# Kernel tuning notes

Measured on AMD Instinct MI355X. Metric: run time of the kernel, lower is better.

Reference implementation:

```python
import math
import jax, jax.numpy as jnp
from jax import lax
import numpy as np

D_MODEL = 1024
BATCH = 4
SEQ = 4096
DEPTH = 4

N_MIXERS = 2
N_NSA_LAYERS = (DEPTH + 1) // 2
N_DIFF_LAYERS = DEPTH // 2
HEAD_DIM = 64
ROPE_DIM = HEAD_DIM // 4
ROPE_THETA = 500000.0
NSA_HEADS = D_MODEL // HEAD_DIM
NSA_GROUPS = 4
NSA_HPG = NSA_HEADS // NSA_GROUPS
CMP_BLOCK = 32
CMP_STRIDE = 16
CMP_HIDDEN = 2 * HEAD_DIM
SEL_BLOCK = 64
SEL_TOPK = 16
WINDOW = 512
NSA_Q_CHUNK = 64
NSA_Q_W = NSA_HEADS * HEAD_DIM
NSA_KV_W = NSA_GROUPS * HEAD_DIM
NSA_IN = NSA_Q_W + 6 * NSA_KV_W + 3 * NSA_HEADS
DIFF_HEADS = D_MODEL // (2 * HEAD_DIM)
DIFF_V_DIM = 2 * HEAD_DIM
DIFF_W = DIFF_HEADS * 2 * HEAD_DIM
DIFF_IN = 3 * DIFF_W
ATT_BLOCK = 128
D_FF = 4 * D_MODEL
EPS = 1e-6
NEG_INF = -1e30
SEL_FORCE = 1e6


def rms_norm(x, g):
    xf = x.astype(jnp.float32)
    y = xf * lax.rsqrt(jnp.mean(xf * xf, axis=-1, keepdims=True) + EPS)
    return (y * g.astype(jnp.float32)).astype(x.dtype)


def rope_tables(positions):
    inv = ROPE_THETA ** (-jnp.arange(0, ROPE_DIM, 2, dtype=jnp.float32) / ROPE_DIM)
    ang = positions.astype(jnp.float32)[..., None] * inv
    return jnp.cos(ang), jnp.sin(ang)


def apply_partial_rope(x, cos, sin):
    half = ROPE_DIM // 2
    shape = cos.shape[:2] + (1,) * (x.ndim - 3) + cos.shape[-1:]
    c = cos.reshape(shape)
    s = sin.reshape(shape)
    x1 = x[..., :half].astype(jnp.float32)
    x2 = x[..., half:ROPE_DIM].astype(jnp.float32)
    rot = jnp.concatenate([x1 * c - x2 * s, x2 * c + x1 * s], axis=-1).astype(x.dtype)
    return jnp.concatenate([rot, x[..., ROPE_DIM:]], axis=-1)


def masked_softmax(s, mask):
    return jax.nn.softmax(jnp.where(mask, s, NEG_INF), axis=-1) * mask


def compress_blocks(blk, pe, w1, w2):
    B, NC = blk.shape[:2]
    z = (blk + pe[:, None, :]).transpose(0, 1, 3, 2, 4).reshape(B, NC, NSA_GROUPS, CMP_BLOCK * HEAD_DIM)
    return jax.nn.silu(z @ w1) @ w2


def nsa_mixer(h, cos, sin, w_in, b_gate, q_gain, k_gain, pe_k, w_ck1, w_ck2, pe_v, w_cv1, w_cv2, w_out):
    B, S, _ = h.shape
    G, HPG, dh = NSA_GROUPS, NSA_HPG, HEAD_DIM
    scale = 1.0 / math.sqrt(dh)
    sizes = [NSA_Q_W] + [NSA_KV_W] * 6 + [3 * NSA_HEADS]
    q, kc, vc, ks, vs, kw, vw, gl = jnp.split(h @ w_in, list(np.cumsum(sizes)[:-1]), axis=-1)
    q = rms_norm(q.reshape(B, S, NSA_HEADS, dh), q_gain)
    q_rot = apply_partial_rope(q, cos, sin)
    q_cmp = q.reshape(B, S, G, HPG, dh).transpose(0, 2, 3, 1, 4)
    q_rot = q_rot.reshape(B, S, G, HPG, dh).transpose(0, 2, 3, 1, 4)
    gates = jax.nn.sigmoid(gl.astype(jnp.float32) + b_gate.astype(jnp.float32)).reshape(B, S, NSA_HEADS, 3)

    n_cmp = (S - CMP_BLOCK) // CMP_STRIDE + 1
    idx = jnp.arange(n_cmp)[:, None] * CMP_STRIDE + jnp.arange(CMP_BLOCK)[None, :]
    kc = kc.reshape(B, S, G, dh)
    vc = vc.reshape(B, S, G, dh)
    k_cmp = rms_norm(compress_blocks(kc[:, idx], pe_k, w_ck1, w_ck2), k_gain[0]).transpose(0, 2, 1, 3)
    v_cmp = compress_blocks(vc[:, idx], pe_v, w_cv1, w_cv2).transpose(0, 2, 1, 3)
    cmp_start = jnp.arange(n_cmp) * CMP_STRIDE
    cmp_end = cmp_start + CMP_BLOCK - 1
    n_sel = S // SEL_BLOCK
    top_n = min(SEL_TOPK, n_sel)
    sel_start = jnp.arange(n_sel) * SEL_BLOCK
    overlap = ((cmp_start[:, None] <= sel_start[None, :] + SEL_BLOCK - 1)
               & (cmp_end[:, None] >= sel_start[None, :])).astype(jnp.float32)

    ks = apply_partial_rope(rms_norm(ks.reshape(B, S, G, dh), k_gain[1]), cos, sin)
    ks_blk = ks.transpose(0, 2, 1, 3).reshape(B, G, n_sel, SEL_BLOCK, dh)
    vs_blk = vs.reshape(B, S, G, dh).transpose(0, 2, 1, 3).reshape(B, G, n_sel, SEL_BLOCK, dh)
    kw = apply_partial_rope(rms_norm(kw.reshape(B, S, G, dh), k_gain[2]), cos, sin)
    pad = ((0, 0), (0, 0), (WINDOW, 0), (0, 0))
    kw_pad = jnp.pad(kw.transpose(0, 2, 1, 3), pad)
    vw_pad = jnp.pad(vw.reshape(B, S, G, dh).transpose(0, 2, 1, 3), pad)
    b_idx = jnp.arange(B)[:, None, None, None]
    g_idx = jnp.arange(G)[None, :, None, None]
    blk_ids = jnp.arange(n_sel)
    QC = NSA_Q_CHUNK

    def chunk(ci):
        s0 = ci * QC
        t = s0 + jnp.arange(QC)
        qc_ = lax.dynamic_slice_in_dim(q_cmp, s0, QC, axis=3)
        qr_ = lax.dynamic_slice_in_dim(q_rot, s0, QC, axis=3)
        sc = jnp.einsum('bghqd,bgcd->bghqc', qc_, k_cmp).astype(jnp.float32) * scale
        pc = masked_softmax(sc, cmp_end[None, :] <= t[:, None])
        o_cmp = jnp.einsum('bghqc,bgcd->bghqd', pc.astype(v_cmp.dtype), v_cmp)
        imp = jnp.einsum('bghqc,cs->bgqs', pc, overlap)
        bt = (t // SEL_BLOCK)[:, None]
        valid = blk_ids[None, :] <= bt
        forced = (blk_ids[None, :] == 0) | (blk_ids[None, :] == bt) | (blk_ids[None, :] == bt - 1)
        imp = jnp.where(forced, SEL_FORCE, jnp.where(valid, imp, -1.0))
        _, sel = lax.top_k(imp, top_n)
        kg = ks_blk[b_idx, g_idx, sel]
        vg = vs_blk[b_idx, g_idx, sel]
        ss = jnp.einsum('bghqd,bgqnld->bghqnl', qr_, kg).astype(jnp.float32) * scale
        tok = sel[..., None] * SEL_BLOCK + jnp.arange(SEL_BLOCK)
        ms = (tok <= t[:, None, None])[:, :, None]
        shp = ss.shape
        ps = masked_softmax(ss.reshape(shp[:4] + (top_n * SEL_BLOCK,)),
                            ms.reshape(ms.shape[:4] + (top_n * SEL_BLOCK,))).reshape(shp)
        o_sel = jnp.einsum('bghqnl,bgqnld->bghqd', ps.astype(vg.dtype), vg)
        kw_ = lax.dynamic_slice_in_dim(kw_pad, s0, WINDOW + QC, axis=2)
        vw_ = lax.dynamic_slice_in_dim(vw_pad, s0, WINDOW + QC, axis=2)
        kpos = s0 - WINDOW + jnp.arange(WINDOW + QC)
        mw = (kpos[None, :] <= t[:, None]) & (kpos[None, :] > t[:, None] - WINDOW) & (kpos[None, :] >= 0)
        sw = jnp.einsum('bghqd,bgkd->bghqk', qr_, kw_).astype(jnp.float32) * scale
        o_win = jnp.einsum('bghqk,bgkd->bghqd', masked_softmax(sw, mw).astype(vw_.dtype), vw_)
        g = lax.dynamic_slice_in_dim(gates, s0, QC, axis=1)
        g = g.reshape(B, QC, G, HPG, 3).transpose(0, 2, 3, 1, 4).astype(o_win.dtype)
        o = g[..., 0:1] * o_cmp + g[..., 1:2] * o_sel + g[..., 2:3] * o_win
        return o.transpose(0, 3, 1, 2, 4).reshape(B, QC, NSA_Q_W)

    outs = lax.map(chunk, jnp.arange(S // QC))
    return outs.transpose(1, 0, 2, 3).reshape(B, S, NSA_Q_W) @ w_out


def diff_mixer(h, cos, sin, layer_depth, w_in, q_gain, k_gain, lq1, lk1, lq2, lk2, subln_g, w_out):
    B, S, _ = h.shape
    dh = HEAD_DIM
    scale = 1.0 / math.sqrt(dh)
    q, k, v = jnp.split(h @ w_in, [DIFF_W, 2 * DIFF_W], axis=-1)
    q = apply_partial_rope(rms_norm(q.reshape(B, S, DIFF_HEADS, 2, dh), q_gain), cos, sin)
    k = apply_partial_rope(rms_norm(k.reshape(B, S, DIFF_HEADS, 2, dh), k_gain), cos, sin)
    q = q.transpose(0, 2, 3, 1, 4)
    k = k.transpose(0, 2, 3, 1, 4)
    v = v.reshape(B, S, DIFF_HEADS, DIFF_V_DIM).transpose(0, 2, 1, 3)
    lam_init = 0.8 - 0.6 * math.exp(-0.3 * (layer_depth - 1))
    lam = (jnp.exp(jnp.sum(lq1.astype(jnp.float32) * lk1.astype(jnp.float32)))
           - jnp.exp(jnp.sum(lq2.astype(jnp.float32) * lk2.astype(jnp.float32))) + lam_init)
    kpos = jnp.arange(S)

    def block(bi):
        s0 = bi * ATT_BLOCK
        qb = lax.dynamic_slice_in_dim(q, s0, ATT_BLOCK, axis=3)
        s = jnp.einsum('bhcqd,bhckd->bhcqk', qb, k).astype(jnp.float32) * scale
        t = s0 + jnp.arange(ATT_BLOCK)
        p = masked_softmax(s, kpos[None, :] <= t[:, None])
        a = p[:, :, 0] - lam * p[:, :, 1]
        o = jnp.einsum('bhqk,bhkd->bhqd', a.astype(v.dtype), v)
        o = rms_norm(o, subln_g) * (1.0 - lam_init)
        return o.transpose(0, 2, 1, 3).reshape(B, ATT_BLOCK, DIFF_W)

    outs = lax.map(block, jnp.arange(S // ATT_BLOCK))
    return outs.transpose(1, 0, 2, 3).reshape(B, S, DIFF_W) @ w_out


def setup_inputs(seed: int = 0) -> dict:
    key = jax.random.key(seed)
    ks = iter(jax.random.split(key, 32))
    D = D_MODEL

    def nrm(shape, scale):
        return jax.random.normal(next(ks), shape, jnp.float32) * scale

    def gain(shape):
        return 1.0 + nrm(shape, 0.02)

    x = nrm((BATCH, SEQ, D), 1.0)
    c = nrm((BATCH, D), 1.0)
    offsets = jax.random.randint(next(ks), (BATCH, 1), 0, 1024, dtype=jnp.int32)
    positions = (offsets + jnp.arange(SEQ, dtype=jnp.int32)[None, :]).astype(jnp.int32)
    NL, NDF = N_NSA_LAYERS, N_DIFF_LAYERS
    return {
        'x': x, 'c': c, 'positions': positions,
        'ln_mix_g': gain((DEPTH, D)), 'ln_mlp_g': gain((DEPTH, D)),
        'w_ada': nrm((DEPTH, D, 6 * D), D ** -0.5), 'b_ada': nrm((DEPTH, 6 * D), 0.01),
        'w_mlp_in': nrm((DEPTH, D, D_FF), D ** -0.5), 'w_mlp_out': nrm((DEPTH, D_FF, D), D_FF ** -0.5),
        'nsa_w_in': nrm((NL, D, NSA_IN), D ** -0.5), 'nsa_b_gate': nrm((NL, 3 * NSA_HEADS), 0.01),
        'nsa_q_gain': gain((NL, HEAD_DIM)), 'nsa_k_gain': gain((NL, 3, HEAD_DIM)),
        'nsa_pe_k': nrm((NL, CMP_BLOCK, HEAD_DIM), 0.1),
        'nsa_w_ck1': nrm((NL, CMP_BLOCK * HEAD_DIM, CMP_HIDDEN), (CMP_BLOCK * HEAD_DIM) ** -0.5),
        'nsa_w_ck2': nrm((NL, CMP_HIDDEN, HEAD_DIM), CMP_HIDDEN ** -0.5),
        'nsa_pe_v': nrm((NL, CMP_BLOCK, HEAD_DIM), 0.1),
        'nsa_w_cv1': nrm((NL, CMP_BLOCK * HEAD_DIM, CMP_HIDDEN), (CMP_BLOCK * HEAD_DIM) ** -0.5),
        'nsa_w_cv2': nrm((NL, CMP_HIDDEN, HEAD_DIM), CMP_HIDDEN ** -0.5),
        'nsa_w_out': nrm((NL, NSA_Q_W, D), NSA_Q_W ** -0.5),
        'diff_w_in': nrm((NDF, D, DIFF_IN), D ** -0.5),
        'diff_q_gain': gain((NDF, HEAD_DIM)), 'diff_k_gain': gain((NDF, HEAD_DIM)),
        'diff_lq1': nrm((NDF, HEAD_DIM), 0.1), 'diff_lk1': nrm((NDF, HEAD_DIM), 0.1),
        'diff_lq2': nrm((NDF, HEAD_DIM), 0.1), 'diff_lk2': nrm((NDF, HEAD_DIM), 0.1),
        'diff_subln_g': gain((NDF, DIFF_V_DIM)),
        'diff_w_out': nrm((NDF, DIFF_W, D), DIFF_W ** -0.5),
    }


def reference(x, c, positions, ln_mix_g, ln_mlp_g, w_ada, b_ada, w_mlp_in, w_mlp_out,
              nsa_w_in, nsa_b_gate, nsa_q_gain, nsa_k_gain, nsa_pe_k, nsa_w_ck1, nsa_w_ck2,
              nsa_pe_v, nsa_w_cv1, nsa_w_cv2, nsa_w_out,
              diff_w_in, diff_q_gain, diff_k_gain, diff_lq1, diff_lk1, diff_lq2, diff_lk2,
              diff_subln_g, diff_w_out):
# ... rest of the reference not shown
```

## Files before the change

kernel.hip:

```cpp
#include <hip/hip_runtime.h>
#include <hip/hip_cooperative_groups.h>
#include <hip/hip_bf16.h>
#include <cstdio>
#include <cstdint>
#include <cstring>
#include <utility>
namespace cg = cooperative_groups;

typedef unsigned short bf16_t;
typedef unsigned long long u64;

constexpr int D = 1024, NB = 4, S = 4096, T = NB * S, DFF = 4096;
constexpr int NSA_IN = 2608, NSA_P = 2816, DIFF_IN = 3072;
constexpr float EPS = 1e-6f;
constexpr float C2 = 0.125f * 1.4426950408889634f;
constexpr int NTHR = 512;
constexpr int LDS_BYTES = 147456;

constexpr size_t MiB = 1u << 20;
constexpr size_t WS_CTL = 0, CTL_ZERO_BYTES = 1 * MiB;
constexpr int CW_BAR = 4096;
constexpr int MISC_OFF = LDS_BYTES - 64;
constexpr size_t WS_MOD = 1 * MiB;
constexpr size_t WS_ROPE = 2 * MiB;
constexpr size_t WS_SMALL = 3 * MiB;
constexpr size_t WS_WT = 4 * MiB;
constexpr size_t WT_LAYER = 24 * MiB, WT_OUT = 6 * MiB, WT_MI = 8 * MiB, WT_MO = 16 * MiB;
constexpr size_t WS_W1T = 100 * MiB;
constexpr size_t WS_H = 104 * MiB;
constexpr size_t WS_PROJ = 136 * MiB;
constexpr size_t WS_ATT = 232 * MiB;
constexpr size_t WS_OC = 328 * MiB;
constexpr size_t WS_KCMP = 360 * MiB;
constexpr size_t WS_VCMP = 361 * MiB;
constexpr size_t WS_SEL = 362 * MiB;
constexpr size_t WS_HID = 136 * MiB;
constexpr size_t WS_END = 364 * MiB;

struct Params {
  const float* x; const float* c; const int* pos; const float* ln_mix_g; const float* ln_mlp_g;
  const float* w_ada; const float* b_ada; const float* w_mlp_in; const float* w_mlp_out;
  const float* nsa_w_in; const float* nsa_b_gate; const float* nsa_q_gain; const float* nsa_k_gain;
  const float* nsa_pe_k; const float* nsa_w_ck1; const float* nsa_w_ck2; const float* nsa_pe_v; const float* nsa_w_cv1; const float* nsa_w_cv2; const float* nsa_w_out;
  const float* diff_w_in; const float* diff_q_gain; const float* diff_k_gain; const float* diff_lq1; const float* diff_lk1; const float* diff_lq2; const float* diff_lk2; const float* diff_subln_g; const float* diff_w_out;
  float* out; unsigned char* ws; int ph_lo, ph_hi;
};

typedef __attribute__((address_space(4))) const unsigned char* kptr_t;
template <class Tp> __device__ __forceinline__ Tp karg_load(unsigned off) {
  asm volatile("" : "+s"(off));
  kptr_t kp = (kptr_t)__builtin_amdgcn_kernarg_segment_ptr();
  return *(const __attribute__((address_space(4))) Tp*)(kp + off);
}
__device__ __forceinline__ int tid_() { int t = (int)threadIdx.x; asm volatile("" : "+v"(t)); return t; }
__device__ __forceinline__ int bid_() { int t = (int)blockIdx.x; asm volatile("" : "+s"(t)); return t; }
__device__ __forceinline__ int gdim_() { int t = (int)gridDim.x; asm volatile("" : "+s"(t)); return t; }
#define P(m) karg_load<decltype(Params::m)>((unsigned)offsetof(Params, m))
__device__ __forceinline__ float bf2f(unsigned v) { return __uint_as_float(v << 16); }
__device__ __forceinline__ unsigned f2bf(float f) { unsigned u = __float_as_uint(f); return (u + 0x7fffu + ((u >> 16) & 1u)) >> 16; }
__device__ __forceinline__ unsigned pk2(float lo, float hi) { return f2bf(lo) | (f2bf(hi) << 16); }
__device__ __forceinline__ void unpack8(const uint4 v, float* f) {
  f[0] = bf2f(v.x & 0xffffu); f[1] = bf2f(v.x >> 16); f[2] = bf2f(v.y & 0xffffu); f[3] = bf2f(v.y >> 16);
  f[4] = bf2f(v.z & 0xffffu); f[5] = bf2f(v.z >> 16); f[6] = bf2f(v.w & 0xffffu); f[7] = bf2f(v.w >> 16);
}
__device__ __forceinline__ uint4 pack8(const float* f) { uint4 v; v.x = pk2(f[0], f[1]); v.y = pk2(f[2], f[3]); v.z = pk2(f[4], f[5]); v.w = pk2(f[6], f[7]); return v; }
__device__ __forceinline__ float wave_sum(float v) {
#pragma unroll
  for (int o = 1; o < 64; o <<= 1) v += __shfl_xor(v, o);
  return v;
}
__device__ __forceinline__ float lam_init_of(int j) { return j == 0 ? 0.35550906759096934f : 0.5560582041556406f; }

namespace pg8 {
#define PG8_LAS __attribute__((address_space(3)))
typedef unsigned short bf16_t;
typedef short bf16x8 __attribute__((ext_vector_type(8)));
typedef float f32x4 __attribute__((ext_vector_type(4)));
typedef unsigned u32x4 __attribute__((ext_vector_type(4)));
constexpr int BM = 256, BK = 64, HALF = 128, HTB = HALF * BK * 2  , STAGE_BYTES = 8 * HTB, NXCD = 8, WGM = 8;

__host__ __device__ __forceinline__ int lds_byte(int r, int c) { const int st = (r >> 4) * 2 + (c >> 5), rr = r & 15, cc = c & 31, ob = rr * 64 + cc * 2; return st * 1024 + (ob ^ (((ob >> 9) & 1) << 5)); }
__host__ __device__ __forceinline__ void stage_rc(int b, int& R, int& C) { const int st = b / 1024, sb = b % 1024, swz = sb ^ (((sb >> 9) & 1) << 5); R = (st >> 1) * 16 + swz / 64; C = (st & 1) * 32 + (swz % 64) / 2; }
__host__ __device__ __forceinline__ int perm32(int rho) { const int n = rho >> 4, i = rho & 15; return 8 * (i >> 2) + 4 * n + (i & 3); }

struct Unit { int pm, pn; };
struct Gemm { const bf16_t* A; const bf16_t* Bt; int M, N, K; };

struct StaticOrder {
    int nM, nN, nwg, G, c;
    __host__ __device__ void init(int M, int N, int G_, int c_) { nM = M / BM; nN = N / BM; nwg = nM * nN; G = G_; c = c_; }
    __host__ __device__ bool next(int i, Unit& u) const {
        const long L = (long)i * G + c; if (L >= nwg) return false;
        int wgid = (int)L; { const int q = nwg / NXCD, r = nwg % NXCD, xcd = wgid % NXCD, off = wgid / NXCD; wgid = (xcd < r ? xcd * (q + 1) : r * (q + 1) + (xcd - r) * q) + off; }
        const int nig = WGM * nN, gid = wgid / nig, fm = gid * WGM, gsz = (nM - fm) < WGM ? (nM - fm) : WGM;
        u.pm = fm + ((wgid % nig) % gsz); u.pn = (wgid % nig) / gsz; return true;
    }
    __device__ __forceinline__ void a_ready(const Unit&) const {}
    __device__ __forceinline__ void done(const Unit&) const {}
};


__device__ __forceinline__ unsigned cvt_pk_bf16(float lo, float hi) { unsigned r; asm volatile("v_cvt_pk_bf16_f32 %0, %1, %2" : "=v"(r) : "v"(lo), "v"(hi)); return r; }
template <int ACT  > struct EpiBf16 {
    static constexpr bool PERM = true, AFTER_DRAIN = false;
    bf16_t* O; int ldc;
    __device__ __forceinline__ void operator()(const f32x4 (&acc)[2][2][4][2], const Unit& u, int wr, int wc, int fr, int fq) const {
        const int row0 = u.pm * BM + wr * 64 + fr; const int col0 = u.pn * BM + wc * 32 + 8 * fq;
#pragma unroll
        for (int ai = 0; ai < 2; ++ai)
#pragma unroll
            for (int m = 0; m < 4; ++m) { bf16_t* rowp = O + (size_t)(row0 + ai * HALF + m * 16) * ldc + col0;
#pragma unroll
                for (int bj = 0; bj < 2; ++bj) { f32x4 v0 = acc[ai][bj][m][0], v1 = acc[ai][bj][m][1];
                    if (ACT == 2) {
#pragma unroll
                        for (int e = 0; e < 4; ++e) { float a = v0[e] > 0.f ? v0[e] : 0.f; v0[e] = a * a; float b = v1[e] > 0.f ? v1[e] : 0.f; v1[e] = b * b; } }
                    u32x4 w; w.x = cvt_pk_bf16(v0[0], v0[1]); w.y = cvt_pk_bf16(v0[2], v0[3]); w.z = cvt_pk_bf16(v1[0], v1[1]); w.w = cvt_pk_bf16(v1[2], v1[3]);
                    *(u32x4*)(rowp + bj * HALF) = w; } }
    }
};
struct EpiResid {
    static constexpr bool PERM = false, AFTER_DRAIN = false;
    const float* xin; float* xout; const float* gate;
    __device__ __forceinline__ void operator()(const f32x4 (&acc)[2][2][4][2], const Unit& u, int wr, int wc, int fr, int fq) const {
        const int col0 = u.pn * BM + wc * 32 + 4 * fq; const int b = (u.pm * BM) >> 12;
        f32x4 gv[2][2];
#pragma unroll
        for (int bj = 0; bj < 2; ++bj)
#pragma unroll
            for (int n = 0; n < 2; ++n) gv[bj][n] = *(const f32x4*)(gate + (size_t)b * 6144 + col0 + bj * HALF + n * 16);
#pragma unroll
        for (int ai = 0; ai < 2; ++ai)
#pragma unroll
            for (int m = 0; m < 4; ++m) { const size_t off = (size_t)(u.pm * BM + ai * HALF + wr * 64 + m * 16 + fr) * 1024 + col0;
#pragma unroll
                for (int bj = 0; bj < 2; ++bj)
#pragma unroll
                    for (int n = 0; n < 2; ++n) { const f32x4 xi = *(const f32x4*)(xin + off + bj * HALF + n * 16); *(f32x4*)(xout + off + bj * HALF + n * 16) = xi + gv[bj][n] * acc[ai][bj][m][n]; }
                if (m & 1) asm volatile("" ::: "memory"); }
    }
};

template <class Epi, class Sched, bool ALIGN_EPI = false, bool SP2 = false>
__device__ __forceinline__ void gemm_phase(PG8_LAS unsigned char* lds, const Gemm g, const Sched& S, const Epi& E) {
    const int tid = tid_(), wid = __builtin_amdgcn_readfirstlane(tid >> 6), lane = tid & 63, wr = wid >> 2, wc = wid & 3, fr = lane & 15, fq = lane >> 4;
    const int K = g.K, nt = K / BK;
    unsigned voffA[2], voffB[2];
#pragma unroll
    for (int i = 0; i < 2; ++i) { int R, C; stage_rc(tid * 16 + i * 8192, R, C); const int Rb = Epi::PERM ? ((R & ~31) + perm32(R & 31)) : R;
        voffA[i] = (unsigned)(R * K + C) * 2u; voffB[i] = (unsigned)(Rb * K + C) * 2u; }
    const size_t kstep = (size_t)(BK * 2);
    const size_t hstep = (size_t)HALF * K * 2;
    const size_t tstep = 2 * hstep;
    const unsigned ldsw = (unsigned)wid * 1024u;
    const int aoff = lds_byte(wr * 64 + fr, fq * 8), boff = lds_byte(wc * 32 + fr, fq * 8);
#define PG8_SA(b, h) (((b) * 2 + (h)) * HTB)
#define PG8_SB(b, h) ((4 + (b) * 2 + (h)) * HTB)
#define PG8_STAGE(bufoff, gbase, voff) do { _Pragma("unroll") for (int _i = 0; _i < 2; ++_i) \
        __builtin_amdgcn_global_load_lds((const unsigned*)((const char*)(gbase) + (voff)[_i]), (PG8_LAS unsigned*)(lds + (bufoff) + ldsw + _i * 8192), 16, 0, 0); } while (0)
#define PG8_LDA(dst, b, h) do { _Pragma("unroll") for (int m = 0; m < 4; ++m) _Pragma("unroll") for (int k = 0; k < 2; ++k) dst[m][k] = *(const PG8_LAS bf16x8*)(lds + PG8_SA(b, h) + aoff + m * 2048 + k * 1024); } while (0)
#define PG8_LDB(dst, b, h) do { _Pragma("unroll") for (int n = 0; n < 2; ++n) _Pragma("unroll") for (int k = 0; k < 2; ++k) dst[n][k] = *(const PG8_LAS bf16x8*)(lds + PG8_SB(b, h) + boff + n * 2048 + k * 1024); } while (0)
#define PG8_MMA(ai, bj, At, Bt) do { __builtin_amdgcn_s_setprio(1); _Pragma("unroll") for (int m = 0; m < 4; ++m) _Pragma("unroll") for (int n = 0; n < 2; ++n) _Pragma("unroll") for (int k = 0; k < 2; ++k) \
        acc[ai][bj][m][n] = __builtin_amdgcn_mfma_f32_16x16x32_bf16(Bt[n][k], At[m][k], acc[ai][bj][m][n], 0, 0, 0); __builtin_amdgcn_s_setprio(0); } while (0)
#define PG8_WAIT_V(n) asm volatile("s_waitcnt vmcnt(" #n ")" ::: "memory")
#define PG8_WAIT_L(n) asm volatile("s_waitcnt lgkmcnt(" #n ")" ::: "memory")
#define PG8_BAR __builtin_amdgcn_s_barrier()
#define PG8_SCHED __builtin_amdgcn_sched_barrier(0)
    Unit cur, nxt; int ui = 0;
    if (!S.next(0, cur)) return;
    f32x4 acc[2][2][4][2];
// ... 660 lines not shown
  }
}

template <int DV, int MODE>
__device__ __forceinline__ void attn_naive_unit(int b, int qc, const bf16_t* Qp, int ldq, const bf16_t* Kp, const bf16_t* Vp, int ldkv, bf16_t* Op, int ldo, const u64* selmask, unsigned char* lds) {
  constexpr int DVS = DV / 8;
  float* Ks = (float*)lds;
  float* Vs = Ks + 64 * 64;
  const int tid = tid_(), qi = tid & 63, sl = tid >> 6;
  const int qabs = qc * 64 + qi;
  const size_t rowq = (size_t)b * S + qabs;
  float q[64];
#pragma unroll
  for (int i = 0; i < 8; ++i) unpack8(*(const uint4*)(Qp + rowq * ldq + i * 8), q + i * 8);
  float m = -INFINITY, l = 0.f, o[DVS];
#pragma unroll
  for (int i = 0; i < DVS; ++i) o[i] = 0.f;
  u64 msk = 0ull; if (MODE == 1) msk = selmask[qabs];
  const int t_lo = (MODE == 2) ? (qc > 8 ? qc - 8 : 0) : 0;
  for (int tt = t_lo; tt <= qc; ++tt) {
    __syncthreads();
    { const int key = tid >> 3, ch = tid & 7; float f[8];
      unpack8(*(const uint4*)(Kp + ((size_t)b * S + tt * 64 + key) * ldkv + ch * 8), f);
#pragma unroll
      for (int i = 0; i < 8; ++i) Ks[key * 64 + ch * 8 + i] = f[i];
#pragma unroll
      for (int r = 0; r < DV / 64; ++r) {
        unpack8(*(const uint4*)(Vp + ((size_t)b * S + tt * 64 + key) * ldkv + r * 64 + ch * 8), f);
#pragma unroll
        for (int i = 0; i < 8; ++i) Vs[key * DV + r * 64 + ch * 8 + i] = f[i];
      } }
    __syncthreads();
    const bool tile_on = (MODE == 1) ? (((msk >> tt) & 1ull) != 0ull) : true;
    if (tile_on) {
      for (int jk = 0; jk < 64; ++jk) {
        const int key = tt * 64 + jk;
        bool valid = key <= qabs; if (MODE == 2) valid = valid && (key > qabs - 512);
        if (valid) {
          float s = 0.f;
#pragma unroll
          for (int d = 0; d < 64; d += 4) { const float4 kk = *(const float4*)(Ks + jk * 64 + d); s += q[d] * kk.x + q[d + 1] * kk.y + q[d + 2] * kk.z + q[d + 3] * kk.w; }
          const float mn = fmaxf(m, s); const float sc = exp2f(m - mn), pp = exp2f(s - mn);
          l = l * sc + pp;
#pragma unroll
          for (int i = 0; i < DVS; ++i) o[i] = o[i] * sc + pp * Vs[jk * DV + sl * DVS + i];
          m = mn;
        }
      }
    }
  }
  const float inv = l > 0.f ? 1.0f / l : 0.f;
  bf16_t* op = Op + rowq * ldo + sl * DVS;
  if (DVS == 8) { float r[8];
#pragma unroll
    for (int i = 0; i < 8; ++i) r[i] = o[i] * inv;
    *(uint4*)op = pack8(r);
  } else {
#pragma unroll
    for (int h2 = 0; h2 < DVS / 8; ++h2) { float r[8];
#pragma unroll
      for (int i = 0; i < 8; ++i) r[i] = o[h2 * 8 + i] * inv;
      *(uint4*)(op + h2 * 8) = pack8(r); }
  }
}

__device__ __forceinline__ void ph_attn_diff(unsigned char* lds) {
  const bf16_t* PROJ = (const bf16_t*)(P(ws) + WS_PROJ); bf16_t* ATT = (bf16_t*)(P(ws) + WS_ATT);
  const int NU = NB * 64 * 16;
  for (int u = bid_(); u < NU; u += gdim_()) {
    const int vh = u & 15, qc = 63 - ((u >> 4) & 63), b = u >> 10;
    const int h8 = vh >> 1, c = vh & 1;
    attn_naive_unit<128, 0>(b, qc, PROJ + vh * 64, DIFF_IN, PROJ + 1024 + vh * 64, PROJ + 2048 + h8 * 128, DIFF_IN, ATT + c * 1024 + h8 * 128, 2048, nullptr, lds);
  }
}
__device__ __forceinline__ void ph_attn_sel(unsigned char* lds) {
  const bf16_t* PROJ = (const bf16_t*)(P(ws) + WS_PROJ); bf16_t* OSEL = (bf16_t*)(P(ws) + WS_ATT + 32 * MiB);
  const u64* SEL = (const u64*)(P(ws) + WS_SEL);
  const int NU = NB * 64 * 16;
  for (int u = bid_(); u < NU; u += gdim_()) {
    const int hd = u & 15, qc = 63 - ((u >> 4) & 63), b = u >> 10, g = hd >> 2;
    attn_naive_unit<64, 1>(b, qc, PROJ + hd * 64, NSA_P, PROJ + 1536 + g * 64, PROJ + 1792 + g * 64, NSA_P, OSEL + hd * 64, D, SEL + (size_t)(b * 4 + g) * S, lds);
  }
}
__device__ __forceinline__ void ph_attn_win(unsigned char* lds) {
  const bf16_t* PROJ = (const bf16_t*)(P(ws) + WS_PROJ); bf16_t* OWIN = (bf16_t*)(P(ws) + WS_ATT + 64 * MiB);
  const int NU = NB * 64 * 16;
  for (int u = bid_(); u < NU; u += gdim_()) {
    const int hd = u & 15, qc = (u >> 4) & 63, b = u >> 10, g = hd >> 2;
    attn_naive_unit<64, 2>(b, qc, PROJ + hd * 64, NSA_P, PROJ + 2048 + g * 64, PROJ + 2304 + g * 64, NSA_P, OWIN + hd * 64, D, nullptr, lds);
  }
}

__device__ __forceinline__ void ph_compress(int j, unsigned char* lds) {
  typedef short bf16x8_t __attribute__((ext_vector_type(8))); typedef float f32x16_t __attribute__((ext_vector_type(16)));
  const bf16_t* PROJ = (const bf16_t*)(P(ws) + WS_PROJ);
  unsigned char* Xb = lds;
  float* part = (float*)(lds + 67584);
  float* hid = part + 2 * 32 * 128;
  const int tid = tid_(), lane = tid & 63, wave = tid >> 6, r = lane & 31, h = lane >> 5, nb = wave & 3, kh = wave >> 2;
  for (int it = bid_(); it < 256; it += gdim_()) {
    const int rt = it & 7, kv = (it >> 3) & 1, bg = it >> 4, b = bg >> 2, g = bg & 3;
    const bf16_t* W1T = (const bf16_t*)(P(ws) + WS_W1T) + (size_t)(j * 2 + kv) * 128 * 2048;
    const float* w2 = (kv ? P(nsa_w_cv2) : P(nsa_w_ck2)) + (size_t)j * 128 * 64;
    const int colbase = (kv ? 1280 : 1024) + g * 64;
    __syncthreads();
    for (int i = tid; i < 528 * 8; i += NTHR) { const int tk = i >> 3, ch = i & 7, tok = 512 * rt + tk;
      uint4 v = make_uint4(0u, 0u, 0u, 0u); if (tok < S) v = *(const uint4*)(PROJ + ((size_t)b * S + tok) * NSA_P + colbase + ch * 8);
      *(uint4*)(Xb + tk * 128 + ((ch ^ ((tk >> 4) & 7)) * 16)) = v; }
    __syncthreads();
    f32x16_t acc;
#pragma unroll
    for (int q = 0; q < 16; ++q) acc[q] = 0.f;
    const bf16_t* wrow = W1T + (size_t)(nb * 32 + r) * 2048 + 8 * h;
#pragma unroll 2
    for (int l = 16 * kh; l < 16 * kh + 16; ++l) {
      const int tk = 16 * r + l; const unsigned char* xr = Xb + tk * 128; const int sw = (tk >> 4) & 7;
#pragma unroll
      for (int dq = 0; dq < 4; ++dq) {
        const bf16x8_t av = *(const bf16x8_t*)(xr + (((2 * dq + h) ^ sw) * 16));
        const bf16x8_t bv = *(const bf16x8_t*)(wrow + l * 64 + 16 * dq);
        acc = __builtin_amdgcn_mfma_f32_32x32x16_bf16(av, bv, acc, 0, 0, 0);
      }
    }
#pragma unroll
    for (int q = 0; q < 16; ++q) part[(kh * 32 + ((q & 3) + 8 * (q >> 2) + 4 * h)) * 128 + nb * 32 + r] = acc[q];
    __syncthreads();
    const float* CB = (const float*)(P(ws) + WS_SMALL) + 64 + (j * 2 + kv) * 128;
    for (int i = tid; i < 32 * 128; i += NTHR) { const float hs = part[i] + part[4096 + i] + CB[i & 127]; hid[i] = hs / (1.f + expf(-hs)); }
    __syncthreads();
    { const int e = tid & 63, rq = tid >> 6; float o0 = 0.f, o1 = 0.f, o2 = 0.f, o3 = 0.f;
      for (int hh = 0; hh < 128; ++hh) { const float wv = w2[hh * 64 + e];
        o0 += hid[(rq * 4 + 0) * 128 + hh] * wv; o1 += hid[(rq * 4 + 1) * 128 + hh] * wv; o2 += hid[(rq * 4 + 2) * 128 + hh] * wv; o3 += hid[(rq * 4 + 3) * 128 + hh] * wv; }
      float ov[4] = {o0, o1, o2, o3};
      bf16_t* KC = (bf16_t*)(P(ws) + WS_KCMP);
      bf16_t* VT = (bf16_t*)(P(ws) + WS_VCMP);
#pragma unroll
      for (int rr = 0; rr < 4; ++rr) { const int c = 32 * rt + rq * 4 + rr; float v = ov[rr];
        if (kv == 0) { const float ss = wave_sum(v * v); v = v * (1.0f / sqrtf(ss * (1.0f / 64.0f) + EPS)) * P(nsa_k_gain)[j * 192 + e]; }
        if (c >= 255) v = 0.f;
        if (kv == 0) KC[((size_t)bg * 256 + c) * 64 + e] = (bf16_t)f2bf(v); else VT[((size_t)bg * 64 + e) * 256 + c] = (bf16_t)f2bf(v); }
    }
  }
}

__device__ __forceinline__ void ph_cmp_attn(unsigned char* lds) {
  typedef short bf16x8_t __attribute__((ext_vector_type(8))); typedef float f32x16_t __attribute__((ext_vector_type(16)));
  unsigned char* Kimg = lds;
  unsigned char* VTl = lds + 32768;
  float* IMP = (float*)(lds + 32768 + 33280);
  const bf16_t* QC = (const bf16_t*)(P(ws) + WS_OC);
  const bf16_t* KC = (const bf16_t*)(P(ws) + WS_KCMP); const bf16_t* VT = (const bf16_t*)(P(ws) + WS_VCMP);
  bf16_t* OCMP = (bf16_t*)(P(ws) + WS_ATT);
  u64* SEL = (u64*)(P(ws) + WS_SEL);
  const int tid = tid_(), lane = tid & 63, wave = tid >> 6, r32 = lane & 31, hi = lane >> 5, hh = wave >> 1, qh = wave & 1;
  const int G = gdim_(), bx = bid_(); const int v0 = (G % 8 == 0) ? (bx % 8) * (G / 8) + bx / 8 : bx;
  for (int vcu = v0; vcu < 256; vcu += G) {
    const int bg = vcu >> 4, b = bg >> 2, g = bg & 3;
    __syncthreads();
    for (int i = tid; i < 2048; i += NTHR) { const int c = i >> 3, ch = i & 7; *(uint4*)(Kimg + ch * 4096 + c * 16) = *(const uint4*)(KC + ((size_t)bg * 256 + c) * 64 + ch * 8); }
    for (int i = tid; i < 4096; i += NTHR) { const int d = i >> 6, c8 = i & 63; *(uint2*)(VTl + d * 520 + c8 * 8) = *(const uint2*)(VT + ((size_t)bg * 64 + d) * 256 + c8 * 4); }
#pragma unroll 1
    for (int ui = 0; ui < 4; ++ui) {
      const int qc = (vcu & 15) + 16 * ui, t0 = qc * 64;
      __syncthreads();
      for (int i = tid; i < 64 * 65; i += NTHR) IMP[i] = 0.f;
      const int t = t0 + 32 * qh + r32;
      bf16x8_t qr[4];
      { const bf16_t* qp = QC + ((size_t)b * S + t) * D + (g * 4 + hh) * 64 + hi * 8;
#pragma unroll
        for (int d0 = 0; d0 < 4; ++d0) qr[d0] = *(const bf16x8_t*)(qp + d0 * 16); }
      __syncthreads();
      const int nc = 4 * qc + 2 * qh + 1, nct = (nc + 31) >> 5;
      int climit = (t - 31) >> 4; if (climit > 254) climit = 254;
      const int cfull = (t0 + 32 * qh - 31) >> 4;
#define CMP_TILE(PACC, ct) do { \
        _Pragma("unroll") for (int q = 0; q < 16; ++q) PACC[q] = 0.f; \
        _Pragma("unroll") for (int d0 = 0; d0 < 4; ++d0) { const bf16x8_t kf = *(const bf16x8_t*)(Kimg + (2 * d0 + hi) * 4096 + (32 * (ct) + r32) * 16); PACC = __builtin_amdgcn_mfma_f32_32x32x16_bf16(kf, qr[d0], PACC, 0, 0, 0); } \
        if (32 * (ct) + 31 > cfull) { const int rel = climit - 32 * (ct) - 4 * hi; \
          _Pragma("unroll") for (int q = 0; q < 16; ++q) PACC[q] = (((q & 3) + 8 * (q >> 2)) <= rel) ? PACC[q] : -INFINITY; } } while (0)
      float mx = -INFINITY, sum = 0.f;
#pragma unroll 1
      for (int ct = 0; ct < nct; ++ct) { f32x16_t pacc; CMP_TILE(pacc, ct);
        float tm = pacc[0];
#pragma unroll
        for (int q = 1; q < 16; ++q) tm = fmaxf(tm, pacc[q]);
        const float mn = fmaxf(mx, tm), mns = (mn == -INFINITY) ? 0.f : mn;
        float ts = 0.f;
#pragma unroll
        for (int q = 0; q < 16; ++q) ts += __builtin_amdgcn_exp2f(pacc[q] - mns);
        sum = sum * __builtin_amdgcn_exp2f(mx - mns) + ts; mx = mn; }
      { const float mo = __shfl_xor(mx, 32), so = __shfl_xor(sum, 32); const float M = fmaxf(mx, mo), Ms = (M == -INFINITY) ? 0.f : M;
        sum = sum * __builtin_amdgcn_exp2f(mx - Ms) + so * __builtin_amdgcn_exp2f(mo - Ms); mx = Ms; }
      const float ms = mx;
      const float inv = sum > 0.f ? 1.0f / sum : 0.f;
      f32x16_t o0, o1;
#pragma unroll
      for (int q = 0; q < 16; ++q) { o0[q] = 0.f; o1[q] = 0.f; }
      float* improw = IMP + (32 * qh + r32) * 65;
#pragma unroll 1
      for (int ct = 0; ct < nct; ++ct) {
        f32x16_t pr; CMP_TILE(pr, ct);
#pragma unroll
        for (int q = 0; q < 16; ++q) pr[q] = __builtin_amdgcn_exp2f(pr[q] - ms) * inv;
#pragma unroll
        for (int g4 = 0; g4 < 4; ++g4) { const int mi = 8 * ct + 2 * g4 + hi; const float last = pr[4 * g4 + 3];
          atomicAdd(improw + mi, (pr[4 * g4] + pr[4 * g4 + 1]) + (pr[4 * g4 + 2] + last));
          if (mi + 1 < 64) atomicAdd(improw + mi + 1, last); }
#pragma unroll
        for (int s2 = 0; s2 < 2; ++s2) {
          uint4 pw; pw.x = pg8::cvt_pk_bf16(pr[8 * s2 + 0], pr[8 * s2 + 1]); pw.y = pg8::cvt_pk_bf16(pr[8 * s2 + 2], pr[8 * s2 + 3]);
          pw.z = pg8::cvt_pk_bf16(pr[8 * s2 + 4], pr[8 * s2 + 5]); pw.w = pg8::cvt_pk_bf16(pr[8 * s2 + 6], pr[8 * s2 + 7]);
          const bf16x8_t pa = __builtin_bit_cast(bf16x8_t, pw);
          const int cb = (32 * ct + 16 * s2 + 4 * hi) * 2;
          { const uint2 lo = *(const uint2*)(VTl + r32 * 520 + cb), hi2 = *(const uint2*)(VTl + r32 * 520 + cb + 16);
            uint4 vv; vv.x = lo.x; vv.y = lo.y; vv.z = hi2.x; vv.w = hi2.y; o0 = __builtin_amdgcn_mfma_f32_32x32x16_bf16(pa, __builtin_bit_cast(bf16x8_t, vv), o0, 0, 0, 0); }
          { const uint2 lo = *(const uint2*)(VTl + (32 + r32) * 520 + cb), hi2 = *(const uint2*)(VTl + (32 + r32) * 520 + cb + 16);
            uint4 vv; vv.x = lo.x; vv.y = lo.y; vv.z = hi2.x; vv.w = hi2.y; o1 = __builtin_amdgcn_mfma_f32_32x32x16_bf16(pa, __builtin_bit_cast(bf16x8_t, vv), o1, 0, 0, 0); }
        }
      }
#undef CMP_TILE
      { bf16_t* op = OCMP + ((size_t)b * S + t0 + 32 * qh) * D + (g * 4 + hh) * 64 + r32;
#pragma unroll
        for (int q = 0; q < 16; ++q) { const int row = (q & 3) + 8 * (q >> 2) + 4 * hi; op[(size_t)row * D] = (bf16_t)f2bf(o0[q]); op[(size_t)row * D + 32] = (bf16_t)f2bf(o1[q]); } }
      __syncthreads();
#pragma unroll 1
      for (int k8 = 0; k8 < 8; ++k8) {
        const int qi = wave * 8 + k8, tq = t0 + qi, bt = tq >> 6, sb = lane;
        const float v = IMP[qi * 65 + sb];
        const bool forced = (sb == 0) || (sb == bt) || (sb == bt - 1), valid = sb <= bt;
        const float vv = forced ? (1e6f + (float)(64 - sb)) : (valid ? v : (-1.0f - (float)sb));
        const unsigned bits = __float_as_uint(vv); const unsigned key = (bits & 0x80000000u) ? ~bits : (bits | 0x80000000u);
        unsigned prefix = 0u;
#pragma unroll 1
        for (int bit = 31; bit >= 0; --bit) { const unsigned cand = prefix | (1u << bit); const int cnt = __popcll(__ballot(key >= cand)); if (cnt >= 16) prefix = cand; }
        const u64 gt = __ballot(key > prefix); u64 eq = __ballot(key == prefix);
        int need = 16 - __popcll(gt); u64 m = gt;
        while (need > 0 && eq != 0ull) { const u64 low = eq & (0ull - eq); m |= low; eq ^= low; --need; }
        if (lane == 0) SEL[(size_t)bg * S + tq] = m;
      }
    }
  }
}

__device__ __forceinline__ void ph_combine_nsa(int j) {
  const bf16_t* PROJ = (const bf16_t*)(P(ws) + WS_PROJ);
  const bf16_t* OCMP = (const bf16_t*)(P(ws) + WS_ATT); const bf16_t* OSEL = OCMP + (size_t)T * D; const bf16_t* OWIN = OSEL + (size_t)T * D;
  bf16_t* OC = (bf16_t*)(P(ws) + WS_OC);
  for (size_t i = (size_t)bid_() * NTHR + tid_(); i < (size_t)T * 128; i += (size_t)gdim_() * NTHR) {
    const size_t m = i >> 7; const int cg8 = (int)(i & 127), hd = cg8 >> 3;
    float gt[3];
#pragma unroll
    for (int r = 0; r < 3; ++r) { const float gl = bf2f(PROJ[m * NSA_P + 2560 + hd * 3 + r]) + P(nsa_b_gate)[j * 48 + hd * 3 + r]; gt[r] = 1.0f / (1.0f + expf(-gl)); }
    float a[8], bb[8], cc[8], o[8];
    unpack8(*(const uint4*)(OCMP + m * D + cg8 * 8), a); unpack8(*(const uint4*)(OSEL + m * D + cg8 * 8), bb); unpack8(*(const uint4*)(OWIN + m * D + cg8 * 8), cc);
#pragma unroll
    for (int k = 0; k < 8; ++k) o[k] = gt[0] * a[k] + gt[1] * bb[k] + gt[2] * cc[k];
    *(uint4*)(OC + m * D + cg8 * 8) = pack8(o);
  }
}
__device__ __forceinline__ void ph_combine_diff(int j) {
  const bf16_t* ATT = (const bf16_t*)(P(ws) + WS_ATT); bf16_t* OC = (bf16_t*)(P(ws) + WS_OC);
  const float lam = ((const float*)(P(ws) + WS_SMALL))[j]; const float osc = 1.0f - lam_init_of(j);
  const int tid = tid_(), lane = tid & 63, wave = tid >> 6;
  for (int m = bid_() * 8 + wave; m < T; m += gdim_() * 8) {
#pragma unroll
    for (int it = 0; it < 2; ++it) {
      const int col = it * 512 + lane * 8;
      float a[8], b2[8], o[8]; unpack8(*(const uint4*)(ATT + (size_t)m * 2048 + col), a); unpack8(*(const uint4*)(ATT + (size_t)m * 2048 + 1024 + col), b2);
      float ss = 0.f;
#pragma unroll
      for (int k = 0; k < 8; ++k) { o[k] = a[k] - lam * b2[k]; ss += o[k] * o[k]; }
      ss += __shfl_xor(ss, 1); ss += __shfl_xor(ss, 2); ss += __shfl_xor(ss, 4); ss += __shfl_xor(ss, 8);
      const float rstd = 1.0f / sqrtf(ss * (1.0f / 128.0f) + EPS);
#pragma unroll
      for (int k = 0; k < 8; ++k) o[k] = o[k] * rstd * P(diff_subln_g)[j * 128 + (col & 127) + k] * osc;
      *(uint4*)(OC + (size_t)m * D + col) = pack8(o);
    }
  }
}

constexpr int N_PHASES = 1 + 4 * 10;
constexpr unsigned long long REPEAT_MASK = 0ull;
template <int PH> __device__ __forceinline__ bool phase_body(unsigned char* lds) {
  bool did = true;
  if constexpr (PH == 0) { ph_prologue(lds); __syncthreads(); ph_cmp_bias(lds); __syncthreads(); ph_weights(lds); }
  else {
    constexpr int i = (PH - 1) / 10, lp = (PH - 1) % 10, j = i >> 1; constexpr bool nsa = (i & 1) == 0;
    float* MOD = (float*)(P(ws) + WS_MOD);
    bf16_t* H = (bf16_t*)(P(ws) + WS_H); bf16_t* PROJ = (bf16_t*)(P(ws) + WS_PROJ); bf16_t* OC = (bf16_t*)(P(ws) + WS_OC); bf16_t* HID = (bf16_t*)(P(ws) + WS_HID);
    const float* mod = MOD + (size_t)i * 4 * 6144;
    const float* xcur = (i == 0 && lp < 7) ? P(x) : P(out);
    if constexpr (lp == 0) ph_norm(xcur, P(ln_mix_g) + i * D, mod, 0, 1024, H);
    const bf16_t* WTL = (const bf16_t*)(P(ws) + WS_WT + (size_t)i * WT_LAYER);
    PG8_LAS unsigned char* l3 = (PG8_LAS unsigned char*)lds;
    if constexpr (lp == 1) {
      constexpr int N = nsa ? NSA_P : DIFF_IN;
      pg8::Gemm g{H, WTL, T, N, D}; pg8::StaticOrder S; S.init(T, N, gdim_(), bid_());
      pg8::EpiBf16<0> E{PROJ, N};
      pg8::gemm_phase<pg8::EpiBf16<0>, pg8::StaticOrder, true, true>(l3, g, S, E);
    }
    if constexpr (lp == 2) { if constexpr (nsa) { ph_post_nsa(j, PROJ, OC); ph_compress(j, lds); } else ph_post_diff(j, PROJ); }
    if constexpr (lp == 3) { if constexpr (nsa) { ph_cmp_attn(lds); __syncthreads(); ph_attn_win_fast(lds); } else ph_attn_diff_fast(lds); }
    if constexpr (lp == 4) { if constexpr (nsa) ph_attn_sel_fast(lds); else did = false; }
    if constexpr (lp == 5) { if constexpr (nsa) ph_combine_nsa(j); else ph_combine_diff(j); }
    if constexpr (lp == 6) {
      pg8::Gemm g{OC, WTL + WT_OUT / 2, T, D, D}; pg8::StaticOrder S; S.init(T, D, gdim_(), bid_());
      pg8::EpiResid E{xcur, P(out), mod + 2048};
      pg8::gemm_phase<pg8::EpiResid, pg8::StaticOrder, true, true>(l3, g, S, E);
    }
    if constexpr (lp == 7) ph_norm(P(out), P(ln_mlp_g) + i * D, mod, 3072, 4096, H);
    if constexpr (lp == 8) {
      pg8::Gemm g{H, WTL + WT_MI / 2, T, DFF, D}; pg8::StaticOrder S; S.init(T, DFF, gdim_(), bid_());
      pg8::EpiBf16<2> E{HID, DFF};
      pg8::gemm_phase<pg8::EpiBf16<2>, pg8::StaticOrder, true, true>(l3, g, S, E);
    }
    if constexpr (lp == 9) {
      pg8::Gemm g{HID, WTL + WT_MO / 2, T, D, DFF}; pg8::StaticOrder S; S.init(T, D, gdim_(), bid_());
      pg8::EpiResid E{P(out), P(out), mod + 5120};
      pg8::gemm_phase<pg8::EpiResid, pg8::StaticOrder, true, true>(l3, g, S, E);
    }
  }
  return did;
}
template <int PH> __device__ __forceinline__ void run_phase(unsigned char* lds, int lo, int hi, const XcdBarrier& bar) {
  if (PH < lo || PH >= hi) return;
  const bool did = phase_body<PH>(lds);
  if constexpr (((REPEAT_MASK >> PH) & 1ull) != 0ull) { if (did) { if (PH == 0) cg::this_grid().sync(); else xcd_barrier(bar); phase_body<PH>(lds); } }
  if (did && PH + 1 < hi) { if (PH == 0) cg::this_grid().sync(); else xcd_barrier(bar); }
}
template <int... I> __device__ __forceinline__ void run_all(std::integer_sequence<int, I...>, unsigned char* lds, int lo, int hi, const XcdBarrier& bar) { (run_phase<I>(lds, lo, hi, bar), ...); }
__global__ void __launch_bounds__(NTHR) fwd_kernel(Params p) {
  extern __shared__ __attribute__((aligned(16))) unsigned char lds[];
  volatile __attribute__((address_space(3))) unsigned* misc = (volatile __attribute__((address_space(3))) unsigned*)((__attribute__((address_space(3))) unsigned char*)lds + MISC_OFF);
  if (tid_() < 16) misc[tid_()] = 0u;
  __syncthreads();
  const XcdBarrier bar = xcd_barrier_post((unsigned*)(P(ws) + WS_CTL) + CW_BAR, misc);
  run_all(std::make_integer_sequence<int, N_PHASES>{}, lds, p.ph_lo, p.ph_hi, bar);
}

extern "C" void kernel_launch(void* const* d_in, const int* in_sizes, int n_in, void* d_out, int out_size, void* d_ws, size_t ws_size, hipStream_t stream) {
  static int grid = 0;
  if (grid == 0) {
    if (n_in != 29 || out_size != T * D || ws_size < WS_END) { fprintf(stderr, "kernel_launch: unexpected problem (n_in %d, out %d, ws %zu)\n", n_in, out_size, ws_size); grid = -1; return; }
    int dev = 0, cus = 0, per_cu = 0;
    hipGetDevice(&dev); hipDeviceGetAttribute(&cus, hipDeviceAttributeMultiprocessorCount, dev);
    hipFuncSetAttribute((const void*)fwd_kernel, hipFuncAttributeMaxDynamicSharedMemorySize, LDS_BYTES);
    hipOccupancyMaxActiveBlocksPerMultiprocessor(&per_cu, (const void*)fwd_kernel, NTHR, LDS_BYTES);
    if (per_cu < 1) { fprintf(stderr, "kernel_launch: occupancy query says %d blocks/CU\n", per_cu); per_cu = 1; }
    grid = cus * 1;
    (void)hipGetLastError();
  }
  if (grid < 0) return;
  if (hipMemsetAsync((char*)d_ws + WS_CTL, 0, CTL_ZERO_BYTES, stream) != hipSuccess) { fprintf(stderr, "kernel_launch: memset failed\n"); return; }
  Params p{};
  memcpy((void*)&p, (const void*)d_in, 29 * sizeof(void*));
  p.out = (float*)d_out; p.ws = (unsigned char*)d_ws; p.ph_lo = 0; p.ph_hi = N_PHASES;
  void* args[] = {&p};
  hipError_t e = hipLaunchCooperativeKernel((const void*)fwd_kernel, dim3(grid), dim3(NTHR), args, LDS_BYTES, stream);
  if (e != hipSuccess) fprintf(stderr, "cooperative launch failed: %s (grid %d)\n", hipGetErrorString(e), grid);
}
```

Measured before the change: 4.182 ms.

## Remap compressed attention so each wave handles 8 queries across 4 heads

New measurement: 4.041 ms. 3.4% less time.

```diff
diff --git a/kernel.hip b/kernel.hip
--- a/kernel.hip
+++ b/kernel.hip
@@ -16,6 +16,8 @@
 constexpr float C2 = 0.125f * 1.4426950408889634f;
 constexpr int NTHR = 512;
 constexpr int LDS_BYTES = 147456;
+constexpr unsigned long long REPEAT_MASK = 0ull;
+constexpr int REPEAT_SUB = 0;
 
 constexpr size_t MiB = 1u << 20;
 constexpr size_t WS_CTL = 0, CTL_ZERO_BYTES = 1 * MiB;
@@ -982,27 +984,28 @@
   const bf16_t* KC = (const bf16_t*)(P(ws) + WS_KCMP); const bf16_t* VT = (const bf16_t*)(P(ws) + WS_VCMP);
   bf16_t* OCMP = (bf16_t*)(P(ws) + WS_ATT);
   u64* SEL = (u64*)(P(ws) + WS_SEL);
-  const int tid = tid_(), lane = tid & 63, wave = tid >> 6, r32 = lane & 31, hi = lane >> 5, hh = wave >> 1, qh = wave & 1;
+  const int tid = tid_(), lane = tid & 63, wave = tid >> 6, r32 = lane & 31, hi = lane >> 5, hh = r32 >> 3, q8 = r32 & 7;
   const int G = gdim_(), bx = bid_(); const int v0 = (G % 8 == 0) ? (bx % 8) * (G / 8) + bx / 8 : bx;
   for (int vcu = v0; vcu < 256; vcu += G) {
     const int bg = vcu >> 4, b = bg >> 2, g = bg & 3;
     __syncthreads();
     for (int i = tid; i < 2048; i += NTHR) { const int c = i >> 3, ch = i & 7; *(uint4*)(Kimg + ch * 4096 + c * 16) = *(const uint4*)(KC + ((size_t)bg * 256 + c) * 64 + ch * 8); }
     for (int i = tid; i < 4096; i += NTHR) { const int d = i >> 6, c8 = i & 63; *(uint2*)(VTl + d * 520 + c8 * 8) = *(const uint2*)(VT + ((size_t)bg * 64 + d) * 256 + c8 * 4); }
+    __syncthreads();
+    float* imw = IMP + wave * 8 * 65;
+    bf16_t* stg = (bf16_t*)(lds + 83968) + wave * 2048;
 #pragma unroll 1
     for (int ui = 0; ui < 4; ++ui) {
-      const int qc = (vcu & 15) + 16 * ui, t0 = qc * 64;
-      __syncthreads();
-      for (int i = tid; i < 64 * 65; i += NTHR) IMP[i] = 0.f;
-      const int t = t0 + 32 * qh + r32;
+      const int qc = (vcu & 15) + 16 * ui, t0 = qc * 64, tq0 = t0 + 8 * wave;
+      const int t = tq0 + q8;
+      for (int i = lane; i < 8 * 65; i += 64) imw[i] = 0.f;
       bf16x8_t qr[4];
       { const bf16_t* qp = QC + ((size_t)b * S + t) * D + (g * 4 + hh) * 64 + hi * 8;
 #pragma unroll
         for (int d0 = 0; d0 < 4; ++d0) qr[d0] = *(const bf16x8_t*)(qp + d0 * 16); }
-      __syncthreads();
-      const int nc = 4 * qc + 2 * qh + 1, nct = (nc + 31) >> 5;
+      const int nc = (tq0 + 7 >= 31) ? (((tq0 + 7 - 31) >> 4) + 1) : 0; const int nct = (nc + 31) >> 5;
       int climit = (t - 31) >> 4; if (climit > 254) climit = 254;
-      const int cfull = (t0 + 32 * qh - 31) >> 4;
+      const int cfull = (tq0 - 31) >> 4;
 #define CMP_TILE(PACC, ct) do { \
         _Pragma("unroll") for (int q = 0; q < 16; ++q) PACC[q] = 0.f; \
         _Pragma("unroll") for (int d0 = 0; d0 < 4; ++d0) { const bf16x8_t kf = *(const bf16x8_t*)(Kimg + (2 * d0 + hi) * 4096 + (32 * (ct) + r32) * 16); PACC = __builtin_amdgcn_mfma_f32_32x32x16_bf16(kf, qr[d0], PACC, 0, 0, 0); } \
@@ -1026,16 +1029,21 @@
       f32x16_t o0, o1;
 #pragma unroll
       for (int q = 0; q < 16; ++q) { o0[q] = 0.f; o1[q] = 0.f; }
-      float* improw = IMP + (32 * qh + r32) * 65;
+      float carry = 0.f;
 #pragma unroll 1
       for (int ct = 0; ct < nct; ++ct) {
         f32x16_t pr; CMP_TILE(pr, ct);
 #pragma unroll
         for (int q = 0; q < 16; ++q) pr[q] = __builtin_amdgcn_exp2f(pr[q] - ms) * inv;
-#pragma unroll
-        for (int g4 = 0; g4 < 4; ++g4) { const int mi = 8 * ct + 2 * g4 + hi; const float last = pr[4 * g4 + 3];
-          atomicAdd(improw + mi, (pr[4 * g4] + pr[4 * g4 + 1]) + (pr[4 * g4 + 2] + last));
-          if (mi + 1 < 64) atomicAdd(improw + mi + 1, last); }
+        float qs[4], recv[4];
+#pragma unroll
+        for (int g4 = 0; g4 < 4; ++g4) { float a = (pr[4 * g4] + pr[4 * g4 + 1]) + (pr[4 * g4 + 2] + pr[4 * g4 + 3]), l3 = pr[4 * g4 + 3];
+          a += __shfl_xor(a, 8); l3 += __shfl_xor(l3, 8); a += __shfl_xor(a, 16); l3 += __shfl_xor(l3, 16);
+          qs[g4] = a; recv[g4] = __shfl_xor(l3, 32); }
+        if (hh == 0) {
+#pragma unroll
+          for (int g4 = 0; g4 < 4; ++g4) { const float nb = hi ? recv[g4] : (g4 ? recv[g4 - 1] : carry); imw[q8 * 65 + 8 * ct + 2 * g4 + hi] = qs[g4] + nb; } }
+        carry = recv[3];
 #pragma unroll
         for (int s2 = 0; s2 < 2; ++s2) {
           uint4 pw; pw.x = pg8::cvt_pk_bf16(pr[8 * s2 + 0], pr[8 * s2 + 1]); pw.y = pg8::cvt_pk_bf16(pr[8 * s2 + 2], pr[8 * s2 + 3]);
@@ -1049,14 +1057,20 @@
         }
       }
 #undef CMP_TILE
-      { bf16_t* op = OCMP + ((size_t)b * S + t0 + 32 * qh) * D + (g * 4 + hh) * 64 + r32;
-#pragma unroll
-        for (int q = 0; q < 16; ++q) { const int row = (q & 3) + 8 * (q >> 2) + 4 * hi; op[(size_t)row * D] = (bf16_t)f2bf(o0[q]); op[(size_t)row * D + 32] = (bf16_t)f2bf(o1[q]); } }
-      __syncthreads();
+      if (hh == 0 && hi == 0 && nct > 0 && nct < 8) imw[q8 * 65 + 8 * nct] = carry;
+      {
+#pragma unroll
+        for (int q = 0; q < 16; ++q) { const int row = (q & 3) + 8 * (q >> 2) + 4 * hi; stg[row * 64 + r32] = (bf16_t)f2bf(o0[q]); stg[row * 64 + 32 + r32] = (bf16_t)f2bf(o1[q]); }
+        asm volatile("s_waitcnt lgkmcnt(0)" ::: "memory");
+#pragma unroll
+        for (int i = 0; i < 4; ++i) { const int row = i * 8 + (lane >> 3), ch = lane & 7;
+          *(uint4*)(OCMP + ((size_t)b * S + tq0 + (row & 7)) * D + (g * 4 + (row >> 3)) * 64 + ch * 8) = *(const uint4*)(stg + row * 64 + ch * 8); }
+      }
+      asm volatile("s_waitcnt lgkmcnt(0)" ::: "memory");
 #pragma unroll 1
       for (int k8 = 0; k8 < 8; ++k8) {
-        const int qi = wave * 8 + k8, tq = t0 + qi, bt = tq >> 6, sb = lane;
-        const float v = IMP[qi * 65 + sb];
+        const int tq = tq0 + k8, bt = tq >> 6, sb = lane;
+        const float v = imw[k8 * 65 + sb];
         const bool forced = (sb == 0) || (sb == bt) || (sb == bt - 1), valid = sb <= bt;
         const float vv = forced ? (1e6f + (float)(64 - sb)) : (valid ? v : (-1.0f - (float)sb));
         const unsigned bits = __float_as_uint(vv); const unsigned key = (bits & 0x80000000u) ? ~bits : (bits | 0x80000000u);
@@ -1068,6 +1082,7 @@
         while (need > 0 && eq != 0ull) { const u64 low = eq & (0ull - eq); m |= low; eq ^= low; --need; }
         if (lane == 0) SEL[(size_t)bg * S + tq] = m;
       }
+      asm volatile("s_waitcnt lgkmcnt(0)" ::: "memory");
     }
   }
 }
@@ -1110,7 +1125,6 @@
 }
 
 constexpr int N_PHASES = 1 + 4 * 10;
-constexpr unsigned long long REPEAT_MASK = 0ull;
 template <int PH> __device__ __forceinline__ bool phase_body(unsigned char* lds) {
   bool did = true;
   if constexpr (PH == 0) { ph_prologue(lds); __syncthreads(); ph_cmp_bias(lds); __syncthreads(); ph_weights(lds); }
@@ -1130,7 +1144,7 @@
       pg8::gemm_phase<pg8::EpiBf16<0>, pg8::StaticOrder, true, true>(l3, g, S, E);
     }
     if constexpr (lp == 2) { if constexpr (nsa) { ph_post_nsa(j, PROJ, OC); ph_compress(j, lds); } else ph_post_diff(j, PROJ); }
-    if constexpr (lp == 3) { if constexpr (nsa) { ph_cmp_attn(lds); __syncthreads(); ph_attn_win_fast(lds); } else ph_attn_diff_fast(lds); }
+    if constexpr (lp == 3) { if constexpr (nsa) { ph_cmp_attn(lds); if (REPEAT_SUB == 1) { __syncthreads(); ph_cmp_attn(lds); } __syncthreads(); ph_attn_win_fast(lds); if (REPEAT_SUB == 2) ph_attn_win_fast(lds); } else ph_attn_diff_fast(lds); }
     if constexpr (lp == 4) { if constexpr (nsa) ph_attn_sel_fast(lds); else did = false; }
     if constexpr (lp == 5) { if constexpr (nsa) ph_combine_nsa(j); else ph_combine_diff(j); }
     if constexpr (lp == 6) {
```
